# Performance work log

Measured on AMD Instinct MI355X. Metric: run time of the kernel, lower is better.

The kernel has to match this reference:

```python
import math
import jax, jax.numpy as jnp
from jax import lax
import numpy as np

D_MODEL = 2048
BATCH = 4
SEQ = 2048
DEPTH = 1

HEAD_DIM = 128
FOX_HEADS = 8
FOX_WIDTH = FOX_HEADS * HEAD_DIM
NSA_HEADS = 8
NSA_KV_GROUPS = 2
NSA_HPG = NSA_HEADS // NSA_KV_GROUPS
NSA_WIDTH = NSA_HEADS * HEAD_DIM
NSA_KV_WIDTH = NSA_KV_GROUPS * HEAD_DIM
N_NSA_BRANCHES = 3
CMP_LEN = 32
CMP_STRIDE = 16
CMP_HIDDEN = 256
SEL_LEN = 64
SEL_TOPK = 8
WINDOW = 512
REL_BUCKETS = 32
REL_MAX_DIST = 128
Q_BLOCK = 128
DEEPNORM_ALPHA = (2 * DEPTH) ** 0.25
DEEPNORM_BETA = (8 * DEPTH) ** -0.25
LN_EPS = 1e-5
NEG = -1e30

COL_LAYOUT = (
    ("fox_q", FOX_WIDTH, 1.0),
    ("fox_k", FOX_WIDTH, 1.0),
    ("fox_v", FOX_WIDTH, DEEPNORM_BETA),
    ("fox_f", FOX_HEADS, 1.0),
    ("fox_z", FOX_WIDTH, 1.0),
    ("nsa_q", NSA_WIDTH, 1.0),
    ("nsa_k_cmp", NSA_KV_WIDTH, 1.0),
    ("nsa_v_cmp", NSA_KV_WIDTH, DEEPNORM_BETA),
    ("nsa_k_sel", NSA_KV_WIDTH, 1.0),
    ("nsa_v_sel", NSA_KV_WIDTH, DEEPNORM_BETA),
    ("nsa_k_win", NSA_KV_WIDTH, 1.0),
    ("nsa_v_win", NSA_KV_WIDTH, DEEPNORM_BETA),
    ("nsa_gate", NSA_HEADS * N_NSA_BRANCHES, 1.0),
    ("nsa_z", NSA_WIDTH, 1.0),
    ("merge_a", D_MODEL, 1.0),
    ("merge_b", D_MODEL, 1.0),
)
IN_COLS = sum(c[1] for c in COL_LAYOUT)


def layer_norm(z, g, b):
    zf = z.astype(jnp.float32)
    mu = jnp.mean(zf, axis=-1, keepdims=True)
    var = jnp.mean(jnp.square(zf - mu), axis=-1, keepdims=True)
    return ((zf - mu) * lax.rsqrt(var + LN_EPS) * g + b).astype(z.dtype)


def rel_bucket(dist):
    n = jnp.maximum(dist, 0)
    exact = REL_BUCKETS // 2
    large = exact + (jnp.log(jnp.maximum(n, 1).astype(jnp.float32) / exact)
                     / math.log(REL_MAX_DIST / exact) * (REL_BUCKETS - exact)).astype(jnp.int32)
    return jnp.where(n < exact, n, jnp.minimum(large, REL_BUCKETS - 1))


def fox_attention(q, k, v, log_f):
    B, S, H, dh = q.shape
    nq = S // Q_BLOCK
    c = jnp.cumsum(log_f, axis=1).transpose(0, 2, 1)
    qb = q.reshape(B, nq, Q_BLOCK, H, dh).transpose(1, 0, 2, 3, 4)
    cb = c.reshape(B, H, nq, Q_BLOCK).transpose(2, 0, 1, 3)
    s_pos = jnp.arange(S)
    scale = dh ** -0.5

    def block(args):
        qc, cc, q0 = args
        t_pos = q0 + jnp.arange(Q_BLOCK)
        s = jnp.einsum('bqhd,bshd->bhqs', qc, k).astype(jnp.float32) * scale
        s = s + cc[..., None] - c[:, :, None, :]
        s = jnp.where(s_pos[None, :] <= t_pos[:, None], s, NEG)
        p = jax.nn.softmax(s, axis=-1).astype(v.dtype)
        return jnp.einsum('bhqs,bshd->bqhd', p, v)

    o = lax.map(block, (qb, cb, jnp.arange(nq) * Q_BLOCK))
    return o.transpose(1, 0, 2, 3, 4).reshape(B, S, H, dh)


def nsa_attention(q, kc_raw, vc_raw, ks, vs, kw, vw, gates,
                  cmp_pos_k, cmp_pos_v, cmp_wk1, cmp_wk2, cmp_wv1, cmp_wv2, rel_bias):
    B, S, H, dh = q.shape
    G, HPG = NSA_KV_GROUPS, NSA_HPG
    scale = dh ** -0.5
    qg = q.reshape(B, S, G, HPG, dh)
    t_pos = jnp.arange(S)

    n_cmp = (S - CMP_LEN) // CMP_STRIDE + 1
    cmp_start = jnp.arange(n_cmp) * CMP_STRIDE
    blk_idx = cmp_start[:, None] + jnp.arange(CMP_LEN)[None, :]

    def compress(raw, pos, w1, w2):
        blocks = raw[:, blk_idx] + pos[None, None, :, None, :]
        flat = blocks.transpose(0, 1, 3, 2, 4).reshape(B, n_cmp, G, CMP_LEN * dh)
        return jax.nn.gelu(flat @ w1) @ w2

    k_cmp = compress(kc_raw, cmp_pos_k, cmp_wk1, cmp_wk2)
    v_cmp = compress(vc_raw, cmp_pos_v, cmp_wv1, cmp_wv2)
    blk_end = cmp_start + CMP_LEN - 1
    cmask = blk_end[None, :] <= t_pos[:, None]
    cbias = rel_bias[rel_bucket(t_pos[:, None] - blk_end[None, :])]
    cbias = cbias.transpose(2, 0, 1).reshape(G, HPG, S, n_cmp)
    sc = jnp.einsum('btghd,bcgd->bghtc', qg, k_cmp).astype(jnp.float32) * scale + cbias
    sc = jnp.where(cmask, sc, NEG)
    p_cmp = jax.nn.softmax(sc, axis=-1) * cmask
    o_cmp = jnp.einsum('bghtc,bcgd->btghd', p_cmp.astype(v_cmp.dtype), v_cmp).reshape(B, S, H, dh)

    n_sel = S // SEL_LEN
    sel_start = jnp.arange(n_sel) * SEL_LEN
    overlap = ((cmp_start[:, None] < sel_start[None, :] + SEL_LEN)
               & (cmp_start[:, None] + CMP_LEN > sel_start[None, :])).astype(jnp.float32)
    imp = jnp.einsum('bgtc,cj->bgtj', jnp.sum(p_cmp, axis=2), overlap)
    cur = t_pos // SEL_LEN
    j = jnp.arange(n_sel)
    forced = (j[None, :] == 0) | (j[None, :] == cur[:, None]) | (j[None, :] == cur[:, None] - 1)
    valid = sel_start[None, :] <= t_pos[:, None]
    imp = jnp.where(valid, jnp.where(forced, -NEG, imp), NEG)
    k_top = min(SEL_TOPK, n_sel)
    _, sel_idx = lax.top_k(imp, k_top)

    nq = S // Q_BLOCK
    qb = qg.reshape(B, nq, Q_BLOCK, G, HPG, dh).transpose(1, 0, 2, 3, 4, 5)
    ib = sel_idx.reshape(B, G, nq, Q_BLOCK, k_top).transpose(2, 0, 1, 3, 4)
    ks_blk = ks.reshape(B, n_sel, SEL_LEN, G, dh).transpose(0, 3, 1, 2, 4)
    vs_blk = vs.reshape(B, n_sel, SEL_LEN, G, dh).transpose(0, 3, 1, 2, 4)
    kw_pad = jnp.pad(kw, ((0, 0), (WINDOW, 0), (0, 0), (0, 0)))
    vw_pad = jnp.pad(vw, ((0, 0), (WINDOW, 0), (0, 0), (0, 0)))
    win_len = WINDOW + Q_BLOCK
    qi = jnp.arange(Q_BLOCK)
    kj = jnp.arange(win_len)
    wdist = WINDOW + qi[:, None] - kj[None, :]
    wband = (wdist >= 0) & (wdist < WINDOW)
    wbias = rel_bias[rel_bucket(wdist)].transpose(2, 0, 1).reshape(G, HPG, Q_BLOCK, win_len)
    tbl = rel_bias.T.reshape(G, HPG, REL_BUCKETS)
    gather_blocks = jax.vmap(jax.vmap(lambda blk, idx: blk[idx]))
    group_bias = jax.vmap(jax.vmap(lambda tg, bk: tg[:, bk]), in_axes=(None, 0))

    def block(args):
        qc, ic, q0 = args
        t = q0 + qi
        kg = gather_blocks(ks_blk, ic)
        vg = gather_blocks(vs_blk, ic)
        spos = ic[..., None] * SEL_LEN + jnp.arange(SEL_LEN)
        sdist = t[None, None, :, None, None] - spos
        ss = (jnp.einsum('bqghd,bgqkld->bghqkl', qc, kg).astype(jnp.float32) * scale
              + group_bias(tbl, rel_bucket(sdist)))
        ss = jnp.where((sdist >= 0)[:, :, None], ss, NEG)
        ps = jax.nn.softmax(ss.reshape(ss.shape[:4] + (-1,)), axis=-1).reshape(ss.shape).astype(vg.dtype)
        o_s = jnp.einsum('bghqkl,bgqkld->bqghd', ps, vg)
        kwc = lax.dynamic_slice_in_dim(kw_pad, q0, win_len, axis=1)
        vwc = lax.dynamic_slice_in_dim(vw_pad, q0, win_len, axis=1)
        sw = jnp.einsum('bqghd,bsgd->bghqs', qc, kwc).astype(jnp.float32) * scale + wbias
        wmask = wband & (q0 - WINDOW + kj >= 0)[None, :]
        sw = jnp.where(wmask, sw, NEG)
        pw = jax.nn.softmax(sw, axis=-1).astype(vwc.dtype)
        o_w = jnp.einsum('bghqs,bsgd->bqghd', pw, vwc)
        return o_s, o_w

    o_sel, o_win = lax.map(block, (qb, ib, jnp.arange(nq) * Q_BLOCK))
    o_sel = o_sel.transpose(1, 0, 2, 3, 4, 5).reshape(B, S, H, dh)
    o_win = o_win.transpose(1, 0, 2, 3, 4, 5).reshape(B, S, H, dh)
    return gates[..., 0:1] * o_cmp + gates[..., 1:2] * o_sel + gates[..., 2:3] * o_win


def hybrid_layer(x, w_in, b_f, cmp_pos_k, cmp_pos_v, cmp_wk1, cmp_wk2, cmp_wv1, cmp_wv2,
                 w_a, w_b, w_o, ln_g, ln_b, rel_bias):
    B, S, _ = x.shape
    h = x @ w_in
    offsets = list(np.cumsum([c[1] for c in COL_LAYOUT])[:-1])
    (fq, fk, fv, ff, fz, nq, nkc, nvc, nks, nvs, nkw, nvw, ng, nz, ga, gb) = jnp.split(h, offsets, axis=-1)
    heads_a = lambda t: t.reshape(B, S, FOX_HEADS, HEAD_DIM)
    kv_b = lambda t: t.reshape(B, S, NSA_KV_GROUPS, HEAD_DIM)

    log_f = jax.nn.log_sigmoid((ff + b_f).astype(jnp.float32))
    o_a = fox_attention(heads_a(fq), heads_a(fk), heads_a(fv), log_f).reshape(B, S, FOX_WIDTH)
    y_a = (o_a * jax.nn.silu(fz)) @ w_a

    gates = jax.nn.sigmoid(ng.reshape(B, S, NSA_HEADS, N_NSA_BRANCHES))
    o_b = nsa_attention(nq.reshape(B, S, NSA_HEADS, HEAD_DIM), kv_b(nkc), kv_b(nvc), kv_b(nks), kv_b(nvs),
                        kv_b(nkw), kv_b(nvw), gates, cmp_pos_k, cmp_pos_v, cmp_wk1, cmp_wk2,
                        cmp_wv1, cmp_wv2, rel_bias).reshape(B, S, NSA_WIDTH)
    y_b = (o_b * jax.nn.silu(nz)) @ w_b

    merged = jax.nn.sigmoid(ga) * y_a + jax.nn.sigmoid(gb) * y_b
    return layer_norm(DEEPNORM_ALPHA * x + merged @ w_o, ln_g, ln_b)


def setup_inputs(seed: int = 0) -> dict:
    key = jax.random.key(seed)
    ks = jax.random.split(key, 16)
    f32 = jnp.float32
    col_scale = jnp.concatenate([jnp.full((c[1],), c[2], f32) for c in COL_LAYOUT])
    kdim = CMP_LEN * HEAD_DIM
    return {
        "x": jax.random.normal(ks[0], (BATCH, SEQ, D_MODEL), f32),
# ... rest of the reference not shown
```

## Files before the change

kernel.hip:

```cpp
#include <hip/hip_runtime.h>
#include <cstdio>
#include <cstdint>

namespace {
constexpr int B_ = 4, S_ = 2048, D_ = 2048, M_ = B_ * S_;
constexpr int INC = 11808;
constexpr int NCMP = 127;
constexpr float SCALE = 0.08838834764831845f;
constexpr float ALPHA = 1.189207115002721f;
constexpr int PITCH = 11776;
constexpr int H_FQ = 0, H_FK = 1024, H_FV = 2048, H_FZ = 3072, H_NQ = 4096, H_KC = 5120, H_VC = 5376, H_KS = 5632, H_VS = 5888,
              H_KW = 6144, H_VW = 6400, H_NZ = 6656, H_GA = 7680, H_GB = 9728;
constexpr size_t MiB = 1u << 20;
constexpr size_t WS_CTL = 0;
constexpr size_t WS_HB = 1 * MiB;
constexpr size_t WS_CN = 185 * MiB;
constexpr size_t WS_LOGF = 186 * MiB;
constexpr size_t WS_NGATE = 187 * MiB;
constexpr size_t WS_CC = 188 * MiB;
constexpr size_t WS_KCMP = 189 * MiB;
constexpr size_t WS_VCMP = 190 * MiB;
constexpr size_t WS_SEL = 191 * MiB;
constexpr size_t WS_OA = 192 * MiB;
constexpr size_t WS_OB = 208 * MiB;
constexpr size_t WS_MRG = 224 * MiB;
constexpr size_t WS_PC = 256 * MiB;
constexpr size_t WS_OAF = 288 * MiB;
constexpr size_t WS_OBF = 320 * MiB;
constexpr size_t WS_XB = 256 * MiB;
constexpr size_t WS_WINT = 288 * MiB;
constexpr size_t WS_T1B = 256 * MiB;
constexpr size_t WS_WABT = 352 * MiB;
constexpr size_t WS_WOT = 360 * MiB;
constexpr size_t WS_W1T = 335 * MiB;
constexpr size_t WS_W2T = 339 * MiB;
constexpr size_t WS_POSW = 340 * MiB;
constexpr size_t WS_END = 368 * MiB;

constexpr int NTHREADS = 512;
constexpr int LDS_BYTES = 147456;

typedef unsigned short bf16_t;
__device__ __forceinline__ float bf2f(bf16_t v) { return __uint_as_float((unsigned)v << 16); }
__device__ __forceinline__ bf16_t f2bf(float f) { unsigned u = __float_as_uint(f); return (bf16_t)((u + 0x7fffu + ((u >> 16) & 1u)) >> 16); }

__device__ __forceinline__ int tid_fresh(int wv) { int t = wv * 64 + (int)__builtin_amdgcn_mbcnt_hi(~0u, __builtin_amdgcn_mbcnt_lo(~0u, 0u)); asm volatile("" : "+v"(t)); return t; }
__device__ __forceinline__ int rel_bucket(int n) {
    if (n < 16) return n < 0 ? 0 : n;
    int b = 16;
    b += n >= 19; b += n >= 21; b += n >= 24; b += n >= 27; b += n >= 31; b += n >= 35; b += n >= 40; b += n >= 46;
    b += n >= 52; b += n >= 59; b += n >= 67; b += n >= 77; b += n >= 87; b += n >= 99; b += n >= 113;
    return b;
}
__device__ __forceinline__ float sigmoidf_(float v) { return 1.f / (1.f + expf(-v)); }
__device__ __forceinline__ float siluf_(float v) { return v / (1.f + expf(-v)); }
__device__ __forceinline__ float log_sigmoidf_(float v) { return fminf(v, 0.f) - log1pf(expf(-fabsf(v))); }
__device__ __forceinline__ float gelu_tanh(float v) { return 0.5f * v * (1.f + tanhf(0.7978845608028654f * (v + 0.044715f * v * v * v))); }

struct Params { const float* in[15]; float* out; unsigned char* ws; };

template <class TA> __device__ __forceinline__ float4 ld4(const TA* p);
template <> __device__ __forceinline__ float4 ld4<float>(const float* p) { return *(const float4*)p; }
template <> __device__ __forceinline__ float4 ld4<bf16_t>(const bf16_t* p) { const uint2 u = *(const uint2*)p; return make_float4(__uint_as_float(u.x << 16), __uint_as_float(u.x & 0xffff0000u), __uint_as_float(u.y << 16), __uint_as_float(u.y & 0xffff0000u)); }

template <class TA, class Epi>
__device__ __forceinline__ void gemm_naive_phase(int wv, const TA* __restrict__ A, const float* __restrict__ Bm, int lda, int ldb, int Mr, int N, int K, const Epi& epi, unsigned char* lds) {
    const int tf = tid_fresh(wv); const int half = tf >> 8, tid = tf & 255, tx = tid & 15, ty = tid >> 4;
    float (*As)[68] = (float (*)[68])(lds + half * 8704);
    float (*Bs)[68] = (float (*)[68])(lds + half * 8704 + 4352);
    const int ntn = (N + 63) / 64, nvb = (Mr / 64) * ntn, stride = gridDim.x * 2;
    const int iters = (nvb + stride - 1) / stride;
    const int ar = tid >> 2, ac = (tid & 3) * 4, br = tid >> 4, bc = (tid & 15) * 4;
    for (int it = 0; it < iters; ++it) {
        const int vb = it * stride + blockIdx.x * 2 + half;
        const bool act = vb < nvb;
        const int m0 = act ? (vb / ntn) * 64 : 0, n0 = act ? (vb % ntn) * 64 : 0;
        float acc[4][4];
#pragma unroll
        for (int i = 0; i < 4; ++i)
#pragma unroll
            for (int j = 0; j < 4; ++j) acc[i][j] = 0.f;
        for (int k0 = 0; k0 < K; k0 += 16) {
            const float4 a = ld4<TA>(A + (size_t)(m0 + ar) * lda + k0 + ac);
            As[ac + 0][ar] = a.x; As[ac + 1][ar] = a.y; As[ac + 2][ar] = a.z; As[ac + 3][ar] = a.w;
            float4 b = make_float4(0.f, 0.f, 0.f, 0.f);
            if (n0 + bc < N) b = *(const float4*)(Bm + (size_t)(k0 + br) * ldb + n0 + bc);
            *(float4*)&Bs[br][bc] = b;
            __syncthreads();
#pragma unroll
            for (int kk = 0; kk < 16; ++kk) {
                const float4 av = *(const float4*)&As[kk][ty * 4];
                const float4 bv = *(const float4*)&Bs[kk][tx * 4];
                const float aa[4] = {av.x, av.y, av.z, av.w}, bb[4] = {bv.x, bv.y, bv.z, bv.w};
#pragma unroll
                for (int i = 0; i < 4; ++i)
#pragma unroll
                    for (int j = 0; j < 4; ++j) acc[i][j] += aa[i] * bb[j];
            }
            __syncthreads();
        }
        if (act) {
#pragma unroll
            for (int i = 0; i < 4; ++i)
#pragma unroll
                for (int j = 0; j < 4; ++j) { const int n = n0 + tx * 4 + j; if (n < N) epi(m0 + ty * 4 + i, n, acc[i][j]); }
        }
    }
}
struct EpiH {
    bf16_t* HB; float* LOGF; float* NGATE; const float* b_f;
    __device__ __forceinline__ void operator()(int m, int n, float a) const {
        if (n < 3072) HB[(size_t)m * PITCH + n] = f2bf(a);
        else if (n < 3080) LOGF[(size_t)m * 8 + (n - 3072)] = log_sigmoidf_(a + b_f[n - 3072]);
        else if (n < 4104) HB[(size_t)m * PITCH + n - 8] = f2bf(siluf_(a));
        else if (n < 6664) HB[(size_t)m * PITCH + n - 8] = f2bf(a);
        else if (n < 6688) NGATE[(size_t)m * 24 + (n - 6664)] = sigmoidf_(a);
        else if (n < 7712) HB[(size_t)m * PITCH + n - 32] = f2bf(siluf_(a));
        else HB[(size_t)m * PITCH + n - 32] = f2bf(sigmoidf_(a));
    }
};
struct EpiGateA { const bf16_t* HB; float* T1; __device__ __forceinline__ void operator()(int m, int n, float a) const { T1[(size_t)m * 2048 + n] = bf2f(HB[(size_t)m * PITCH + H_GA + n]) * a; } };
struct EpiGateB { const bf16_t* HB; const float* T1; bf16_t* MRG; __device__ __forceinline__ void operator()(int m, int n, float a) const { MRG[(size_t)m * 2048 + n] = f2bf(T1[(size_t)m * 2048 + n] + bf2f(HB[(size_t)m * PITCH + H_GB + n]) * a); } };
struct EpiRes { const float* X; float* O; __device__ __forceinline__ void operator()(int m, int n, float a) const { O[(size_t)m * D_ + n] = ALPHA * X[(size_t)m * D_ + n] + a; } };

__device__ __forceinline__ void cumsum_phase(int wv, const float* __restrict__ LOGF, bf16_t* __restrict__ CN) {
    const int tx = tid_fresh(wv); const int lane = tx & 63, gw = blockIdx.x * (NTHREADS / 64) + (tx >> 6);
    if (gw >= B_ * 8) return;
    const int b = gw >> 3, h = gw & 7;
    double run = 0.0;
    for (int i = 0; i < 32; ++i) run += (double)LOGF[(size_t)(b * S_ + lane * 32 + i) * 8 + h];
    double incl = run;
#pragma unroll
    for (int o = 1; o < 64; o <<= 1) { const double v = __shfl_up(incl, o); if (lane >= o) incl += v; }
    double base = incl - run;
    for (int i = 0; i < 32; ++i) { base += (double)LOGF[(size_t)(b * S_ + lane * 32 + i) * 8 + h];         { const float v = (float)(-base * 11.313708498984761); const bf16_t h0 = f2bf(v); const float r1 = v - bf2f(h0); const bf16_t h1 = f2bf(r1); const bf16_t h2 = f2bf(r1 - bf2f(h1));
          uint4 w; w.x = (unsigned)h0 | ((unsigned)h1 << 16); w.y = (unsigned)h2; w.z = 0u; w.w = 0u; *(uint4*)(CN + ((size_t)gw * S_ + lane * 32 + i) * 8) = w; } }
}

__device__ __forceinline__ void ln_phase(int wv, float* __restrict__ X, const float* __restrict__ g, const float* __restrict__ bta, unsigned char* lds) {
    const int tx = tid_fresh(wv); const int half = tx >> 8, tid = tx & 255;
    float* red = (float*)(lds + half * 1024);
    for (int r0 = blockIdx.x * 2; r0 < M_; r0 += gridDim.x * 2) {
        float* xr = X + (size_t)(r0 + half) * D_;
        float v[8]; float s = 0.f;
#pragma unroll
        for (int i = 0; i < 8; ++i) { v[i] = xr[tid + 256 * i]; s += v[i]; }
        red[tid] = s; __syncthreads();
        for (int o = 128; o > 0; o >>= 1) { if (tid < o) red[tid] += red[tid + o]; __syncthreads(); }
        const float mean = red[0] * (1.f / D_); __syncthreads();
        float q = 0.f;
#pragma unroll
        for (int i = 0; i < 8; ++i) { v[i] -= mean; q += v[i] * v[i]; }
        red[tid] = q; __syncthreads();
        for (int o = 128; o > 0; o >>= 1) { if (tid < o) red[tid] += red[tid + o]; __syncthreads(); }
        const float rstd = rsqrtf(red[0] * (1.f / D_) + 1e-5f);
        __syncthreads();
#pragma unroll
        for (int i = 0; i < 8; ++i) xr[tid + 256 * i] = v[i] * rstd * g[tid + 256 * i] + bta[tid + 256 * i];
    }
}


namespace pg8 {
#define PG8_LAS __attribute__((address_space(3)))
typedef unsigned short bf16_t;
typedef short bf16x8 __attribute__((ext_vector_type(8)));
typedef float f32x4 __attribute__((ext_vector_type(4)));
typedef unsigned u32x4 __attribute__((ext_vector_type(4)));
constexpr int BM = 256, BK = 64, HALF = 128, HTB = HALF * BK * 2  , STAGE_BYTES = 8 * HTB, NXCD = 8, WGM = 8;

__host__ __device__ __forceinline__ int lds_byte(int r, int c) { const int st = (r >> 4) * 2 + (c >> 5), rr = r & 15, cc = c & 31, ob = rr * 64 + cc * 2; return st * 1024 + (ob ^ (((ob >> 9) & 1) << 5)); }
__host__ __device__ __forceinline__ void stage_rc(int b, int& R, int& C) { const int st = b / 1024, sb = b % 1024, swz = sb ^ (((sb >> 9) & 1) << 5); R = (st >> 1) * 16 + swz / 64; C = (st & 1) * 32 + (swz % 64) / 2; }
__host__ __device__ __forceinline__ int perm32(int rho) { const int n = rho >> 4, i = rho & 15; return 8 * (i >> 2) + 4 * n + (i & 3); }

struct Unit { int pm, pn; };
struct Gemm { const bf16_t* A; const bf16_t* Bt; int M, N, K; };

struct StaticOrder {
    int nM, nN, nwg, G, c;
    __host__ __device__ void init(int M, int N, int G_, int c_) { nM = M / BM; nN = N / BM; nwg = nM * nN; G = G_; c = c_; }
    __host__ __device__ bool next(int i, Unit& u) const {
        const long L = (long)i * G + c; if (L >= nwg) return false;
        int wgid = (int)L; { const int q = nwg / NXCD, r = nwg % NXCD, xcd = wgid % NXCD, off = wgid / NXCD; wgid = (xcd < r ? xcd * (q + 1) : r * (q + 1) + (xcd - r) * q) + off; }
        const int nig = WGM * nN, gid = wgid / nig, fm = gid * WGM, gsz = (nM - fm) < WGM ? (nM - fm) : WGM;
        u.pm = fm + ((wgid % nig) % gsz); u.pn = (wgid % nig) / gsz; return true;
    }
    __device__ __forceinline__ void a_ready(const Unit&) const {}
    __device__ __forceinline__ void done(const Unit&) const {}
};

__device__ __forceinline__ unsigned cvt_pk_bf16(float lo, float hi) { unsigned r; asm volatile("v_cvt_pk_bf16_f32 %0, %1, %2" : "=v"(r) : "v"(lo), "v"(hi)); return r; }
__device__ __forceinline__ float fast_sigmoid(float v) { return __builtin_amdgcn_rcpf(1.f + __builtin_amdgcn_exp2f(-1.4426950408889634f * v)); }
__device__ __forceinline__ f32x4 act4(f32x4 v, int act) {
    if (act == 0) return v;
    f32x4 s; s[0] = fast_sigmoid(v[0]); s[1] = fast_sigmoid(v[1]); s[2] = fast_sigmoid(v[2]); s[3] = fast_sigmoid(v[3]);
    return act == 1 ? v * s : s;
}
struct EpiH1 {
    static constexpr bool PERM = true, AFTER_DRAIN = false;
    bf16_t* HB; float* LOGF; float* NGATE; const float* b_f;
    __device__ __forceinline__ void operator()(const f32x4 (&acc)[2][2][4][2], const Unit& u, int wr, int wc, int fr, int fq) const {
        const int row0 = u.pm * BM + wr * 64 + fr;
        if (u.pn < 46) {
            const int act = ((u.pn >= 12 && u.pn < 16) || (u.pn >= 26 && u.pn < 30)) ? 1 : (u.pn >= 30 ? 2 : 0);
            const int col0 = u.pn * BM + wc * 32 + 8 * fq;
#pragma unroll
            for (int ai = 0; ai < 2; ++ai)
#pragma unroll
                for (int m = 0; m < 4; ++m) { bf16_t* rowp = HB + (size_t)(row0 + ai * HALF + m * 16) * 11776 + col0;
#pragma unroll
                    for (int bj = 0; bj < 2; ++bj) { const f32x4 v0 = act4(acc[ai][bj][m][0], act), v1 = act4(acc[ai][bj][m][1], act);
                        u32x4 w; w.x = cvt_pk_bf16(v0[0], v0[1]); w.y = cvt_pk_bf16(v0[2], v0[3]); w.z = cvt_pk_bf16(v1[0], v1[1]); w.w = cvt_pk_bf16(v1[2], v1[3]);
                        *(u32x4*)(rowp + bj * HALF) = w; } }
        } else if (wc == 0) {
// ... 140 lines not shown
            } else {
            PG8_LDB(B0, 0, 0); PG8_SCHED; PG8_LDA(At, 0, 0); PG8_STAGE(PG8_SA(1, 1), a1 + hstep, voffA);
            PG8_WAIT_L(8); PG8_BAR; PG8_WAIT_L(0); PG8_MMA(0, 0, At, B0); PG8_BAR; PG8_SCHED;
            PG8_LDB(B1, 0, 1); PG8_STAGE(PG8_SB(0, 0), b2, voffB);
            PG8_BAR; PG8_WAIT_L(0); PG8_MMA(0, 1, At, B1); PG8_BAR;
            PG8_LDA(At, 0, 1); PG8_STAGE(PG8_SA(0, 0), a2, voffA);
            PG8_BAR; PG8_WAIT_L(0); PG8_MMA(1, 0, At, B0); PG8_BAR; PG8_SCHED;
            PG8_STAGE(PG8_SB(0, 1), b2 + hstep, voffB);
            PG8_WAIT_V(6); PG8_BAR; PG8_MMA(1, 1, At, B1); PG8_BAR;
            PG8_LDB(B0, 1, 0); PG8_SCHED; PG8_LDA(At, 1, 0); PG8_STAGE(PG8_SA(0, 1), a2 + hstep, voffA);
            PG8_WAIT_L(8); PG8_BAR; PG8_WAIT_L(0); PG8_MMA(0, 0, At, B0); PG8_BAR; PG8_SCHED;
            PG8_LDB(B1, 1, 1); PG8_STAGE(PG8_SB(1, 0), b3, voffB);
            PG8_BAR; PG8_WAIT_L(0); PG8_MMA(0, 1, At, B1); PG8_BAR;
            PG8_LDA(At, 1, 1); PG8_STAGE(PG8_SA(1, 0), a3, voffA);
            PG8_BAR; PG8_WAIT_L(0); PG8_MMA(1, 0, At, B0); PG8_BAR; PG8_SCHED;
            PG8_STAGE(PG8_SB(1, 1), b3 + hstep, voffB);
            PG8_WAIT_V(6); PG8_BAR; PG8_MMA(1, 1, At, B1); PG8_BAR;
            }
        }
        if constexpr (ALIGN_EPI) { if (wr == 0) PG8_BAR; }
        if constexpr (!Epi::AFTER_DRAIN) { E(acc, cur, wr, wc, fr, fq); S.done(cur); }
        if (!has_next) break;
#pragma unroll
        for (int a = 0; a < 2; ++a)
#pragma unroll
            for (int b = 0; b < 2; ++b)
#pragma unroll
                for (int m = 0; m < 4; ++m)
#pragma unroll
                    for (int n = 0; n < 2; ++n) acc[a][b][m][n] = (f32x4){0.f, 0.f, 0.f, 0.f};
        cur = nxt; cA = nA; cB = nB; ++ui;
        if constexpr (ALIGN_EPI) { if (wr == 1) PG8_BAR; }
    }
    PG8_WAIT_V(0);
    if constexpr (!ALIGN_EPI) { if (wr == 0) PG8_BAR; }
    PG8_BAR;
    if constexpr (Epi::AFTER_DRAIN) { E.fused(acc, cur, wr, wc, fr, fq, lds, wid, lane); S.done(cur); }
#undef PG8_SA
#undef PG8_SB
#undef PG8_STAGE
#undef PG8_LDA
#undef PG8_LDB
#undef PG8_MMA
#undef PG8_WAIT_V
#undef PG8_WAIT_L
#undef PG8_BAR
#undef PG8_SCHED
}
}
__device__ __forceinline__ unsigned pk2(float lo, float hi) { return (unsigned)f2bf(lo) | ((unsigned)f2bf(hi) << 16); }
template <class CS>
__device__ __forceinline__ void transpose_item(const float* __restrict__ W, int K, int ldw, bf16_t* __restrict__ WT, int drow0, int k0, float* scr, int lane, const CS& csrc) {
    const int j = lane & 31; const int sc = csrc(j);
#pragma unroll 8
    for (int i = 0; i < 32; ++i) { const int kk = 2 * i + (lane >> 5); scr[kk * 33 + j] = sc >= 0 ? W[(size_t)(k0 + kk) * ldw + sc] : 0.f; }
    asm volatile("s_waitcnt lgkmcnt(0)" ::: "memory");
    const int c = lane & 7;
#pragma unroll
    for (int jj = 0; jj < 4; ++jj) { const int n = (lane >> 3) + 8 * jj; const float* s = scr + (8 * c) * 33 + n;
        uint4 o; o.x = pk2(s[0 * 33], s[1 * 33]); o.y = pk2(s[2 * 33], s[3 * 33]); o.z = pk2(s[4 * 33], s[5 * 33]); o.w = pk2(s[6 * 33], s[7 * 33]);
        *(uint4*)(WT + (size_t)(drow0 + n) * K + k0 + 8 * c) = o; }
    asm volatile("s_waitcnt lgkmcnt(0)" ::: "memory");
}
__device__ __forceinline__ void p0_phase(int wv, const Params& p, bf16_t* XB, bf16_t* WINT, bf16_t* WABT, bf16_t* WOT, bf16_t* W1T, bf16_t* W2T, float* POSW, unsigned char* lds) {
    const int tx = tid_fresh(wv); const int lane = tx & 63, wave = tx >> 6;
    float* scr = (float*)(lds + wave * 8704);
    const int gw = blockIdx.x * 8 + wave, NGW = gridDim.x * 8;
    constexpr int I_IN = 32 * 376, I_AB = 16 * 64, I_O = 32 * 64, I_1 = 64 * 8, I_2 = 4 * 4;
    for (int it = gw; it < I_IN + 2 * I_AB + I_O + 2 * I_1 + 2 * I_2; it += NGW) {
        int r = it;
        if (r < I_IN) { const int kb = r / 376, nb = r % 376, n0 = nb * 32;
            if (n0 < 11776) { const int s0 = n0 < 3072 ? n0 : (n0 < 6656 ? n0 + 8 : n0 + 32); transpose_item(p.in[1], 2048, INC, WINT, n0, kb * 64, scr, lane, [=](int j) { return s0 + j; }); }
            else if (n0 == 11776) transpose_item(p.in[1], 2048, INC, WINT, n0, kb * 64, scr, lane, [](int j) { return j < 8 ? 3072 + j : 6664 + (j - 8); });
            else transpose_item(p.in[1], 2048, INC, WINT, n0, kb * 64, scr, lane, [](int) { return -1; });
            continue; }
        r -= I_IN;
        if (r < I_AB) { const int kb = r / 64, n0 = (r % 64) * 32; transpose_item(p.in[9], 1024, 2048, WABT, n0, kb * 64, scr, lane, [=](int j) { return n0 + j; }); continue; }
        r -= I_AB;
        if (r < I_AB) { const int kb = r / 64, n0 = (r % 64) * 32; transpose_item(p.in[10], 1024, 2048, WABT, 2048 + n0, kb * 64, scr, lane, [=](int j) { return n0 + j; }); continue; }
        r -= I_AB;
        if (r < I_O) { const int kb = r / 64, n0 = (r % 64) * 32; transpose_item(p.in[11], 2048, 2048, WOT, n0, kb * 64, scr, lane, [=](int j) { return n0 + j; }); continue; }
        r -= I_O;
        if (r < 2 * I_1) { const int kv = r / I_1, q = r % I_1, kb = q / 8, n0 = (q % 8) * 32; transpose_item(kv ? p.in[7] : p.in[5], 4096, 256, W1T + (size_t)kv * 256 * 4096, n0, kb * 64, scr, lane, [=](int j) { return n0 + j; }); continue; }
        r -= 2 * I_1;
        { const int kv = r / I_2, q = r % I_2, kb = q / 4, n0 = (q % 4) * 32; transpose_item(kv ? p.in[8] : p.in[6], 256, 128, W2T + (size_t)kv * 128 * 256, n0, kb * 64, scr, lane, [=](int j) { return n0 + j; }); }
    }
    for (int o = gw; o < 512; o += NGW) { const int kv = o >> 8, n = o & 255; const float* pos = kv ? p.in[4] : p.in[3]; const float* w1 = kv ? p.in[7] : p.in[5];
        float a = 0.f;
        for (int kk = lane; kk < 4096; kk += 64) a += pos[kk] * w1[(size_t)kk * 256 + n];
#pragma unroll
        for (int sft = 32; sft > 0; sft >>= 1) a += __shfl_xor(a, sft);
        if (lane == 0) POSW[o] = a; }
    const float* x = p.in[0];
    for (size_t i = (size_t)blockIdx.x * NTHREADS + tx; i < (size_t)M_ * D_ / 8; i += (size_t)gridDim.x * NTHREADS) {
        const float4 a = *(const float4*)(x + i * 8), b = *(const float4*)(x + i * 8 + 4);
        uint4 o; o.x = pk2(a.x, a.y); o.y = pk2(a.z, a.w); o.z = pk2(b.x, b.y); o.w = pk2(b.z, b.w);
        *(uint4*)(XB + i * 8) = o;
    }
}


__device__ __forceinline__ void compress_fast_phase(int wv, const bf16_t* __restrict__ HB, const bf16_t* __restrict__ W1T, const bf16_t* __restrict__ W2T, const float* __restrict__ POSW,
                                                    bf16_t* __restrict__ KCMP, bf16_t* __restrict__ VCMP, unsigned char* lds) {
    typedef short bf16x8 __attribute__((ext_vector_type(8)));
    typedef float f32x16 __attribute__((ext_vector_type(16)));
    const int tid = tid_fresh(wv), lane = tid & 63, r32 = lane & 31, hi = lane >> 5, wid = wv;
    bf16_t* Hs = (bf16_t*)lds;
    for (int u = blockIdx.x; u < 64; u += gridDim.x) {
        const int kv = u & 1, g = (u >> 1) & 1, ct = (u >> 2) & 3, b = u >> 4;
        const int cl = min(ct * 32 + r32, NCMP - 1);
        const bf16_t* Ap = HB + (size_t)(b * S_ + 16 * cl) * PITCH + (kv ? H_VC : H_KC) + g * 128 + 8 * hi;
        const bf16_t* Bp = W1T + (size_t)kv * 256 * 4096 + (size_t)(wid * 32 + r32) * 4096 + 8 * hi;
        f32x16 acc = {};
        for (int l = 0; l < 32; ++l) {
            bf16x8 a[8], bq[8];
#pragma unroll
            for (int j = 0; j < 8; ++j) { a[j] = *(const bf16x8*)(Ap + (size_t)l * PITCH + j * 16); bq[j] = *(const bf16x8*)(Bp + l * 128 + j * 16); }
#pragma unroll
            for (int j = 0; j < 8; ++j) acc = __builtin_amdgcn_mfma_f32_32x32x16_bf16(a[j], bq[j], acc, 0, 0, 0);
        }
        const int n = wid * 32 + r32; const float pw = POSW[kv * 256 + n];
#pragma unroll
        for (int r = 0; r < 16; ++r) { const float v = acc[r] + pw; const float uu = 1.5957691216057308f * (v + 0.044715f * v * v * v);
            const float gl = v * __builtin_amdgcn_rcpf(1.f + __builtin_amdgcn_exp2f(-1.4426950408889634f * uu));
            Hs[((r & 3) + 8 * (r >> 2) + 4 * hi) * 264 + n] = f2bf(gl); }
        __syncthreads();
        if (wid < 4) {
            const bf16_t* B2 = W2T + (size_t)kv * 128 * 256 + (size_t)(wid * 32 + r32) * 256 + 8 * hi;
            f32x16 acc2 = {};
#pragma unroll
            for (int ks = 0; ks < 16; ++ks) { const bf16x8 a = *(const bf16x8*)(Hs + r32 * 264 + ks * 16 + 8 * hi); const bf16x8 bq = *(const bf16x8*)(B2 + ks * 16);
                acc2 = __builtin_amdgcn_mfma_f32_32x32x16_bf16(a, bq, acc2, 0, 0, 0); }
            bf16_t* out = (kv ? VCMP : KCMP) + (size_t)((b * 2 + g) * 128 + ct * 32) * 128 + wid * 32 + r32;
#pragma unroll
            for (int r = 0; r < 16; ++r) { const int row = (r & 3) + 8 * (r >> 2) + 4 * hi; out[(size_t)row * 128] = (ct * 32 + row < NCMP) ? f2bf(acc2[r]) : (bf16_t)0; }
        }
        __syncthreads();
    }
}

namespace att {
#define LAS __attribute__((address_space(3)))
typedef short bf16x8 __attribute__((ext_vector_type(8)));
typedef short s16x4 __attribute__((ext_vector_type(4)));
typedef float f32x16 __attribute__((ext_vector_type(16)));
typedef float f32x4 __attribute__((ext_vector_type(4)));
typedef unsigned u32x4 __attribute__((ext_vector_type(4)));
constexpr int QBLK = 32, KVBLK = 64;
constexpr int SHM_V = 16384, SHM_K = 16384;
constexpr int L_V = 0, L_K = 2 * SHM_V, L_WS = 65536, L_CN = L_WS + 2048, L_LUT = L_CN + 2048, L_IMPH = L_LUT + 4096, L_IMP2 = L_IMPH + 4 * 64 * 33 * 4, L_SELM = L_IMP2 + 64 * 33 * 4, L_QW = L_SELM + 256, L_END = L_QW + 64;
static_assert(L_END <= 131072, "attention LDS map");
constexpr float THR = 8.f;
constexpr float NEGINF = -__builtin_inff();

#define KSWZ(row, colB) ((row) * 256 + ((colB) ^ (((row) & 7) << 4)))
#define SBAR() __builtin_amdgcn_sched_barrier(0)
__device__ __forceinline__ int v_st(int k, int c) { const int kk = (k & ~0xC) | ((k & 4) << 1) | ((k & 8) >> 1); return ((kk >> 3) * 4 + (c >> 5)) * 512 + ((kk & 7) * 32 + (c & 31)) * 2; }
__device__ __forceinline__ int v_rd_base(int lane) { return ((lane & 3) << 3) | (((lane >> 2) & 3) << 6) | (((lane >> 4) & 1) << 5) | (((lane >> 5) & 1) << 8); }
constexpr int v_rd_off(int d0, int ks, int half) { return d0 * 512 + ks * 4096 + half * 2048; }
__device__ __forceinline__ int crow(int r, int hi) { return (r & 3) + 8 * (r >> 2) + 4 * hi; }
__device__ __forceinline__ unsigned cvtpk(float lo, float hi) { unsigned r; asm volatile("v_cvt_pk_bf16_f32 %0, %1, %2" : "=v"(r) : "v"(lo), "v"(hi)); return r; }

__device__ __forceinline__ void partialSM(f32x16& p0, f32x16& p1, float& m_reg, float& mn, float& alpha) {
    float pmax = p0[0];
#pragma unroll
    for (int r = 1; r < 16; ++r) pmax = fmaxf(pmax, p0[r]);
#pragma unroll
    for (int r = 0; r < 16; ++r) pmax = fmaxf(pmax, p1[r]);
    { auto rr = __builtin_amdgcn_permlane32_swap(__float_as_uint(pmax), __float_as_uint(pmax), false, false);
      pmax = fmaxf(__uint_as_float(rr[0]), __uint_as_float(rr[1])); }
    constexpr float C2 = 1.4426950408889634f * SCALE;
    if (__builtin_expect(__all((pmax - m_reg) * SCALE <= THR), 1)) { mn = m_reg; alpha = 1.f; }
    else { mn = fmaxf(m_reg, pmax); alpha = __builtin_amdgcn_exp2f((m_reg - mn) * C2); m_reg = mn; }
    const float mnL = -mn * C2;
#pragma unroll
    for (int r = 0; r < 16; ++r) p0[r] = fmaf(p0[r], C2, mnL);
#pragma unroll
    for (int r = 0; r < 16; ++r) p1[r] = fmaf(p1[r], C2, mnL);
#pragma unroll
    for (int r = 0; r < 16; ++r) p0[r] = __builtin_amdgcn_exp2f(p0[r]);
}
#define PK4(P, B_, OUT) do { unsigned a0 = cvtpk(P[B_+0], P[B_+1]), a1 = cvtpk(P[B_+2], P[B_+3]);                          \
        unsigned b0 = cvtpk(P[B_+4], P[B_+5]), b1 = cvtpk(P[B_+6], P[B_+7]);                                             \
        auto r0 = __builtin_amdgcn_permlane32_swap(a0, b0, false, false); auto r1 = __builtin_amdgcn_permlane32_swap(a1, b1, false, false); \
        u32x4 w = {r0[0], r1[0], r0[1], r1[1]}; OUT = *reinterpret_cast<bf16x8*>(&w); } while (0)
__device__ __forceinline__ void finishSM(f32x16& p0, f32x16& p1, float alpha, float& l_reg, bf16x8& pa0, bf16x8& pa1, bf16x8& pa2, bf16x8& pa3) {
#pragma unroll
    for (int r = 0; r < 16; ++r) p1[r] = __builtin_amdgcn_exp2f(p1[r]);
    float ps = 0;
#pragma unroll
// ... 359 lines not shown
    }
    nloc = mine > 0u ? mine : 1u; nx = cnt > 0u ? cnt : 1u;
}

__device__ __forceinline__ void xcd_barrier(const XcdBarrier& b) {
    asm volatile("s_waitcnt vmcnt(0)" ::: "memory");
    __syncthreads();
    if (threadIdx.x == 0) {
        unsigned* bar = b.bar;
        __builtin_amdgcn_s_waitcnt(0);
        unsigned nloc = b.st[0], nx = b.st[1];
        if (nloc == 0u) { xcd_barrier_complete(bar, b.x, nloc, nx); b.st[0] = nloc; b.st[1] = nx; }
        const unsigned old = xb_add(&bar[XB_XSUB(b.x)], 1u);
        const unsigned gen = old / nloc;
        if (old + 1u == (gen + 1u) * nloc) {
            __builtin_amdgcn_fence(__ATOMIC_RELEASE, "agent");
            asm volatile("s_waitcnt vmcnt(0)" ::: "memory");
            const unsigned og = xb_add(&bar[XB_TOP], 1u);
            const unsigned tg = og / nx;
            if (og + 1u == (tg + 1u) * nx) xb_add(&bar[XB_TOPGEN], 1u);
            else XB_SPIN(xb_ld(&bar[XB_TOPGEN]) == tg, bar);
            __builtin_amdgcn_fence(__ATOMIC_ACQUIRE, "agent");
            xb_add(&bar[XB_XGEN(b.x)], 1u);
            asm volatile("s_waitcnt vmcnt(0)" ::: "memory");
        } else {
            XB_SPIN(xb_ld(&bar[XB_XGEN(b.x)]) == gen, bar);
            __builtin_amdgcn_fence(__ATOMIC_ACQUIRE, "agent");
            asm volatile("s_waitcnt vmcnt(0)" ::: "memory");
        }
    }
    __syncthreads();
}


__global__ void __launch_bounds__(NTHREADS, 2) fwd_megakernel(const float* i0, const float* i1, const float* i2, const float* i3, const float* i4, const float* i5, const float* i6, const float* i7,
                                                               const float* i8, const float* i9, const float* i10, const float* i11, const float* i12, const float* i13, const float* i14,
                                                               float* out_, unsigned char* ws_) {
    Params p; p.in[0] = i0; p.in[1] = i1; p.in[2] = i2; p.in[3] = i3; p.in[4] = i4; p.in[5] = i5; p.in[6] = i6; p.in[7] = i7; p.in[8] = i8; p.in[9] = i9; p.in[10] = i10; p.in[11] = i11;
    p.in[12] = i12; p.in[13] = i13; p.in[14] = i14; p.out = out_; p.ws = ws_;
    extern __shared__ __attribute__((aligned(16))) unsigned char lds[];
    const int wv = __builtin_amdgcn_readfirstlane(threadIdx.x >> 6);
    PG8_LAS unsigned char* ldsl = (PG8_LAS unsigned char*)lds;
    volatile PG8_LAS unsigned* bst = (volatile PG8_LAS unsigned*)(ldsl + 131072 + 512);
    if (wv == 0) { bst[0] = 0u; bst[1] = 0u; }
    __syncthreads();
    XcdBarrier bar = xcd_barrier_post((unsigned*)(p.ws + WS_CTL) + 4096, bst);
#define WSP(name) size_t name##_z = 0; asm volatile("" : "+s"(name##_z)); unsigned char* name = p.ws + name##_z
    { WSP(ws); p0_phase(wv, p, (bf16_t*)(ws + WS_XB), (bf16_t*)(ws + WS_WINT), (bf16_t*)(ws + WS_WABT), (bf16_t*)(ws + WS_WOT), (bf16_t*)(ws + WS_W1T), (bf16_t*)(ws + WS_W2T), (float*)(ws + WS_POSW), lds); }
    xcd_barrier(bar);
    { WSP(ws); pg8::Gemm g{(bf16_t*)(ws + WS_XB), (bf16_t*)(ws + WS_WINT), M_, 12032, 2048}; pg8::StaticOrder S; S.init(M_, 12032, (int)gridDim.x, (int)blockIdx.x);
      pg8::EpiH1 E{(bf16_t*)(ws + WS_HB), (float*)(ws + WS_LOGF), (float*)(ws + WS_NGATE), p.in[2]};
      pg8::gemm_phase<pg8::EpiH1, pg8::StaticOrder, true, true>(wv, ldsl, g, S, E); }
    xcd_barrier(bar);
    { WSP(ws); cumsum_phase(wv, (float*)(ws + WS_LOGF), (bf16_t*)(ws + WS_CN));
      compress_fast_phase(wv, (bf16_t*)(ws + WS_HB), (bf16_t*)(ws + WS_W1T), (bf16_t*)(ws + WS_W2T), (float*)(ws + WS_POSW), (bf16_t*)(ws + WS_KCMP), (bf16_t*)(ws + WS_VCMP), lds); }
    xcd_barrier(bar);
    { WSP(ws); att::attn_phase(wv, (bf16_t*)(ws + WS_HB), (bf16_t*)(ws + WS_CN), (bf16_t*)(ws + WS_KCMP), (bf16_t*)(ws + WS_VCMP), (float*)(ws + WS_NGATE), p.in[14],
                      (float*)(ws + WS_T1B) + (size_t)blockIdx.x * 32768, (bf16_t*)(ws + WS_OA), (bf16_t*)(ws + WS_OB), (unsigned*)(ws + WS_CTL) + 64, (PG8_LAS char*)lds); }
    xcd_barrier(bar);
    { WSP(ws); pg8::Gemm g{(bf16_t*)(ws + WS_OA), (bf16_t*)(ws + WS_WABT), 2 * M_, 4096, 1024}; pg8::PairOrder S{(int)gridDim.x, (int)blockIdx.x};
      pg8::EpiMerge E{(bf16_t*)(ws + WS_HB), (pg8::u32x4*)(ws + WS_T1B), (bf16_t*)(ws + WS_MRG)};
      pg8::gemm_phase<pg8::EpiMerge, pg8::PairOrder, true, true>(wv, ldsl, g, S, E); }
    xcd_barrier(bar);
    { WSP(ws); pg8::Gemm g{(bf16_t*)(ws + WS_MRG), (bf16_t*)(ws + WS_WOT), M_, 2048, 2048}; pg8::StaticOrder S; S.init(M_, 2048, (int)gridDim.x, (int)blockIdx.x);
      pg8::EpiRes5 E{p.in[0], p.out};
      pg8::gemm_phase<pg8::EpiRes5, pg8::StaticOrder, true, true>(wv, ldsl, g, S, E); }
    xcd_barrier(bar);
    ln_phase(wv, p.out, p.in[12], p.in[13], lds);
#undef WSP
}
}

extern "C" void kernel_launch(void* const* d_in, const int* in_sizes, int n_in, void* d_out, int out_size, void* d_ws, size_t ws_size, hipStream_t stream) {
    static int grid_blocks = 0;
    if (grid_blocks == 0) {
        if (n_in != 15 || ws_size < WS_END || out_size != M_ * D_) { fprintf(stderr, "kernel_launch: unexpected shapes/ws (%d inputs, ws %zu, out %d)\n", n_in, ws_size, out_size); grid_blocks = -1; return; }
        int dev = 0, cus = 0, per_cu = 0;
        (void)hipGetDevice(&dev);
        (void)hipDeviceGetAttribute(&cus, hipDeviceAttributeMultiprocessorCount, dev);
        if (hipFuncSetAttribute((const void*)fwd_megakernel, hipFuncAttributeMaxDynamicSharedMemorySize, LDS_BYTES) != hipSuccess) { fprintf(stderr, "kernel_launch: hipFuncSetAttribute failed\n"); grid_blocks = -1; return; }
        (void)hipOccupancyMaxActiveBlocksPerMultiprocessor(&per_cu, (const void*)fwd_megakernel, NTHREADS, LDS_BYTES);
        if (per_cu < 1) { fprintf(stderr, "kernel_launch: occupancy query says %d blocks/CU\n", per_cu); grid_blocks = -1; return; }
        grid_blocks = cus;
        fprintf(stderr, "kernel_launch: %d CUs, occupancy %d/CU, grid %d, ws %zu\n", cus, per_cu, grid_blocks, ws_size);
    }
    if (grid_blocks < 0) return;
    (void)hipMemsetAsync((char*)d_ws + WS_CTL, 0, 65536, stream);
    void* ptrs[17];
    for (int i = 0; i < 15; ++i) ptrs[i] = d_in[i];
    ptrs[15] = d_out; ptrs[16] = d_ws;
    void* args[17];
    for (int i = 0; i < 17; ++i) args[i] = &ptrs[i];
    hipError_t e = hipLaunchCooperativeKernel((const void*)fwd_megakernel, dim3(grid_blocks), dim3(NTHREADS), args, LDS_BYTES, stream);
    if (e != hipSuccess) fprintf(stderr, "cooperative launch failed: %s (grid %d)\n", hipGetErrorString(e), grid_blocks);
}
```

Measured before the change: 994.7 us.

## Split compression MLP into wider hidden phase, wave-per-row LayerNorm, batched loads

The compression MLP used to run as 64 work units with a serial 32-step K loop. It is now split into a hidden-layer phase over 256 units, where the K dimension is divided across 8 waves and reduced through LDS, and a separate output phase that reads the hidden activations from a new workspace buffer. This costs one extra grid barrier. LayerNorm now processes one row per wave using float4 loads and shuffle reductions instead of LDS tree reductions with many __syncthreads. The weight transpose and the x-to-bf16 conversion batch their loads so more memory requests are in flight at once.

```diff
diff --git a/kernel.hip b/kernel.hip
--- a/kernel.hip
+++ b/kernel.hip
@@ -35,6 +35,7 @@
 constexpr size_t WS_W1T = 335 * MiB;
 constexpr size_t WS_W2T = 339 * MiB;
 constexpr size_t WS_POSW = 340 * MiB;
+constexpr size_t WS_HID = 341 * MiB;
 constexpr size_t WS_END = 368 * MiB;
 
 constexpr int NTHREADS = 512;
@@ -138,28 +139,25 @@
 }
 
 __device__ __forceinline__ void ln_phase(int wv, float* __restrict__ X, const float* __restrict__ g, const float* __restrict__ bta, unsigned char* lds) {
-    const int tx = tid_fresh(wv); const int half = tx >> 8, tid = tx & 255;
-    float* red = (float*)(lds + half * 1024);
-    for (int r0 = blockIdx.x * 2; r0 < M_; r0 += gridDim.x * 2) {
-        float* xr = X + (size_t)(r0 + half) * D_;
-        float v[8]; float s = 0.f;
-#pragma unroll
-        for (int i = 0; i < 8; ++i) { v[i] = xr[tid + 256 * i]; s += v[i]; }
-        red[tid] = s; __syncthreads();
-        for (int o = 128; o > 0; o >>= 1) { if (tid < o) red[tid] += red[tid + o]; __syncthreads(); }
-        const float mean = red[0] * (1.f / D_); __syncthreads();
-        float q = 0.f;
-#pragma unroll
-        for (int i = 0; i < 8; ++i) { v[i] -= mean; q += v[i] * v[i]; }
-        red[tid] = q; __syncthreads();
-        for (int o = 128; o > 0; o >>= 1) { if (tid < o) red[tid] += red[tid + o]; __syncthreads(); }
-        const float rstd = rsqrtf(red[0] * (1.f / D_) + 1e-5f);
-        __syncthreads();
-#pragma unroll
-        for (int i = 0; i < 8; ++i) xr[tid + 256 * i] = v[i] * rstd * g[tid + 256 * i] + bta[tid + 256 * i];
-    }
-}
-
+    const int lane = tid_fresh(wv) & 63;
+    for (int r = blockIdx.x * 8 + wv; r < M_; r += gridDim.x * 8) {
+        float4* xr = (float4*)(X + (size_t)r * D_) + lane;
+        float4 v[8]; float s = 0.f;
+#pragma unroll
+        for (int j = 0; j < 8; ++j) { v[j] = xr[64 * j]; s += (v[j].x + v[j].y) + (v[j].z + v[j].w); }
+#pragma unroll
+        for (int o = 1; o < 64; o <<= 1) s += __shfl_xor(s, o);
+        const float mean = s * (1.f / D_); float q = 0.f;
+#pragma unroll
+        for (int j = 0; j < 8; ++j) { v[j].x -= mean; v[j].y -= mean; v[j].z -= mean; v[j].w -= mean; q += (v[j].x * v[j].x + v[j].y * v[j].y) + (v[j].z * v[j].z + v[j].w * v[j].w); }
+#pragma unroll
+        for (int o = 1; o < 64; o <<= 1) q += __shfl_xor(q, o);
+        const float rstd = rsqrtf(q * (1.f / D_) + 1e-5f);
+#pragma unroll
+        for (int j = 0; j < 8; ++j) { const float4 gg = ((const float4*)g)[lane + 64 * j], bb = ((const float4*)bta)[lane + 64 * j];
+            xr[64 * j] = make_float4(v[j].x * rstd * gg.x + bb.x, v[j].y * rstd * gg.y + bb.y, v[j].z * rstd * gg.z + bb.z, v[j].w * rstd * gg.w + bb.w); }
+    }
+}
 
 namespace pg8 {
 #define PG8_LAS __attribute__((address_space(3)))
@@ -406,8 +404,12 @@
 template <class CS>
 __device__ __forceinline__ void transpose_item(const float* __restrict__ W, int K, int ldw, bf16_t* __restrict__ WT, int drow0, int k0, float* scr, int lane, const CS& csrc) {
     const int j = lane & 31; const int sc = csrc(j);
-#pragma unroll 8
-    for (int i = 0; i < 32; ++i) { const int kk = 2 * i + (lane >> 5); scr[kk * 33 + j] = sc >= 0 ? W[(size_t)(k0 + kk) * ldw + sc] : 0.f; }
+    float v[32];
+    const float* wp = W + (size_t)(k0 + (lane >> 5)) * ldw + (sc >= 0 ? sc : 0);
+#pragma unroll
+    for (int i = 0; i < 32; ++i) v[i] = wp[(size_t)(2 * i) * ldw];
+#pragma unroll
+    for (int i = 0; i < 32; ++i) scr[(2 * i + (lane >> 5)) * 33 + j] = sc >= 0 ? v[i] : 0.f;
     asm volatile("s_waitcnt lgkmcnt(0)" ::: "memory");
     const int c = lane & 7;
 #pragma unroll
@@ -446,50 +448,67 @@
         for (int sft = 32; sft > 0; sft >>= 1) a += __shfl_xor(a, sft);
         if (lane == 0) POSW[o] = a; }
     const float* x = p.in[0];
-    for (size_t i = (size_t)blockIdx.x * NTHREADS + tx; i < (size_t)M_ * D_ / 8; i += (size_t)gridDim.x * NTHREADS) {
-        const float4 a = *(const float4*)(x + i * 8), b = *(const float4*)(x + i * 8 + 4);
-        uint4 o; o.x = pk2(a.x, a.y); o.y = pk2(a.z, a.w); o.z = pk2(b.x, b.y); o.w = pk2(b.z, b.w);
-        *(uint4*)(XB + i * 8) = o;
-    }
-}
-
-
-__device__ __forceinline__ void compress_fast_phase(int wv, const bf16_t* __restrict__ HB, const bf16_t* __restrict__ W1T, const bf16_t* __restrict__ W2T, const float* __restrict__ POSW,
-                                                    bf16_t* __restrict__ KCMP, bf16_t* __restrict__ VCMP, unsigned char* lds) {
+    for (size_t i0 = ((size_t)blockIdx.x * NTHREADS + tx) * 8; i0 < (size_t)M_ * D_; i0 += (size_t)gridDim.x * NTHREADS * 8 * 4) {
+        float4 a[4], b[4];
+#pragma unroll
+        for (int u = 0; u < 4; ++u) { const size_t i = i0 + (size_t)u * gridDim.x * NTHREADS * 8; a[u] = *(const float4*)(x + i); b[u] = *(const float4*)(x + i + 4); }
+#pragma unroll
+        for (int u = 0; u < 4; ++u) { const size_t i = i0 + (size_t)u * gridDim.x * NTHREADS * 8;
+            uint4 o; o.x = pk2(a[u].x, a[u].y); o.y = pk2(a[u].z, a[u].w); o.z = pk2(b[u].x, b[u].y); o.w = pk2(b[u].z, b[u].w);
+            *(uint4*)(XB + i) = o; }
+    }
+}
+
+__device__ __forceinline__ void compress_hidden_phase(int wv, const bf16_t* __restrict__ HB, const bf16_t* __restrict__ W1T, const float* __restrict__ POSW, bf16_t* __restrict__ HID, unsigned char* lds) {
+    typedef short bf16x8 __attribute__((ext_vector_type(8)));
+    typedef float f32x16 __attribute__((ext_vector_type(16)));
+    typedef float f32x4 __attribute__((ext_vector_type(4)));
+    const int tid = tid_fresh(wv), lane = tid & 63, r32 = lane & 31, hi = lane >> 5, wid = wv;
+    PG8_LAS float* red = (PG8_LAS float*)(PG8_LAS unsigned char*)lds;
+    for (int u = blockIdx.x; u < 256; u += gridDim.x) {
+        const int kv = u & 1, g = (u >> 1) & 1, ct = (u >> 2) & 3, nq = (u >> 4) & 3, b = u >> 6;
+        const int cl = min(ct * 32 + r32, NCMP - 1);
+        const bf16_t* Ap = HB + (size_t)(b * S_ + 16 * cl + 4 * wid) * PITCH + (kv ? H_VC : H_KC) + g * 128 + 8 * hi;
+        const bf16_t* Bp = W1T + (size_t)kv * 256 * 4096 + (size_t)(nq * 64 + r32) * 4096 + (4 * wid) * 128 + 8 * hi;
+        f32x16 acc0 = {}, acc1 = {};
+#pragma unroll
+        for (int l = 0; l < 4; ++l) {
+            bf16x8 a[8], b0[8], b1[8];
+#pragma unroll
+            for (int j = 0; j < 8; ++j) { a[j] = *(const bf16x8*)(Ap + (size_t)l * PITCH + j * 16); b0[j] = *(const bf16x8*)(Bp + l * 128 + j * 16); b1[j] = *(const bf16x8*)(Bp + (size_t)32 * 4096 + l * 128 + j * 16); }
+#pragma unroll
+            for (int j = 0; j < 8; ++j) { acc0 = __builtin_amdgcn_mfma_f32_32x32x16_bf16(a[j], b0[j], acc0, 0, 0, 0); acc1 = __builtin_amdgcn_mfma_f32_32x32x16_bf16(a[j], b1[j], acc1, 0, 0, 0); }
+        }
+#pragma unroll
+        for (int r = 0; r < 16; ++r) { red[((wid * 2 + 0) * 16 + r) * 64 + lane] = acc0[r]; red[((wid * 2 + 1) * 16 + r) * 64 + lane] = acc1[r]; }
+        __syncthreads();
+#pragma unroll
+        for (int i = 0; i < 4; ++i) { const int e = tid + 512 * i, t = e >> 10, r = (e >> 6) & 15, ln = e & 63;
+            float s = 0.f;
+#pragma unroll
+            for (int w = 0; w < 8; ++w) s += red[w * 2048 + e];
+            const int row = (r & 3) + 8 * (r >> 2) + 4 * (ln >> 5), n = nq * 64 + t * 32 + (ln & 31);
+            const float v = s + POSW[kv * 256 + n]; const float uu = 1.5957691216057308f * (v + 0.044715f * v * v * v);
+            const float gl = v * __builtin_amdgcn_rcpf(1.f + __builtin_amdgcn_exp2f(-1.4426950408889634f * uu));
+            HID[((size_t)((kv * 4 + b) * 2 + g) * 128 + ct * 32 + row) * 256 + n] = f2bf(gl); }
+        __syncthreads();
+    }
+}
+__device__ __forceinline__ void compress_out_phase(int wv, const bf16_t* __restrict__ HID, const bf16_t* __restrict__ W2T, bf16_t* __restrict__ KCMP, bf16_t* __restrict__ VCMP) {
     typedef short bf16x8 __attribute__((ext_vector_type(8)));
     typedef float f32x16 __attribute__((ext_vector_type(16)));
     const int tid = tid_fresh(wv), lane = tid & 63, r32 = lane & 31, hi = lane >> 5, wid = wv;
-    bf16_t* Hs = (bf16_t*)lds;
+    if (wid >= 4) return;
     for (int u = blockIdx.x; u < 64; u += gridDim.x) {
         const int kv = u & 1, g = (u >> 1) & 1, ct = (u >> 2) & 3, b = u >> 4;
-        const int cl = min(ct * 32 + r32, NCMP - 1);
-        const bf16_t* Ap = HB + (size_t)(b * S_ + 16 * cl) * PITCH + (kv ? H_VC : H_KC) + g * 128 + 8 * hi;
-        const bf16_t* Bp = W1T + (size_t)kv * 256 * 4096 + (size_t)(wid * 32 + r32) * 4096 + 8 * hi;
-        f32x16 acc = {};
-        for (int l = 0; l < 32; ++l) {
-            bf16x8 a[8], bq[8];
-#pragma unroll
-            for (int j = 0; j < 8; ++j) { a[j] = *(const bf16x8*)(Ap + (size_t)l * PITCH + j * 16); bq[j] = *(const bf16x8*)(Bp + l * 128 + j * 16); }
-#pragma unroll
-            for (int j = 0; j < 8; ++j) acc = __builtin_amdgcn_mfma_f32_32x32x16_bf16(a[j], bq[j], acc, 0, 0, 0);
-        }
-        const int n = wid * 32 + r32; const float pw = POSW[kv * 256 + n];
-#pragma unroll
-        for (int r = 0; r < 16; ++r) { const float v = acc[r] + pw; const float uu = 1.5957691216057308f * (v + 0.044715f * v * v * v);
-            const float gl = v * __builtin_amdgcn_rcpf(1.f + __builtin_amdgcn_exp2f(-1.4426950408889634f * uu));
-            Hs[((r & 3) + 8 * (r >> 2) + 4 * hi) * 264 + n] = f2bf(gl); }
-        __syncthreads();
-        if (wid < 4) {
-            const bf16_t* B2 = W2T + (size_t)kv * 128 * 256 + (size_t)(wid * 32 + r32) * 256 + 8 * hi;
-            f32x16 acc2 = {};
-#pragma unroll
-            for (int ks = 0; ks < 16; ++ks) { const bf16x8 a = *(const bf16x8*)(Hs + r32 * 264 + ks * 16 + 8 * hi); const bf16x8 bq = *(const bf16x8*)(B2 + ks * 16);
-                acc2 = __builtin_amdgcn_mfma_f32_32x32x16_bf16(a, bq, acc2, 0, 0, 0); }
-            bf16_t* out = (kv ? VCMP : KCMP) + (size_t)((b * 2 + g) * 128 + ct * 32) * 128 + wid * 32 + r32;
-#pragma unroll
-            for (int r = 0; r < 16; ++r) { const int row = (r & 3) + 8 * (r >> 2) + 4 * hi; out[(size_t)row * 128] = (ct * 32 + row < NCMP) ? f2bf(acc2[r]) : (bf16_t)0; }
-        }
-        __syncthreads();
+        const bf16_t* A2 = HID + ((size_t)((kv * 4 + b) * 2 + g) * 128 + ct * 32 + r32) * 256 + 8 * hi;
+        const bf16_t* B2 = W2T + (size_t)kv * 128 * 256 + (size_t)(wid * 32 + r32) * 256 + 8 * hi;
+        f32x16 acc2 = {};
+#pragma unroll
+        for (int ks = 0; ks < 16; ++ks) acc2 = __builtin_amdgcn_mfma_f32_32x32x16_bf16(*(const bf16x8*)(A2 + ks * 16), *(const bf16x8*)(B2 + ks * 16), acc2, 0, 0, 0);
+        bf16_t* out = (kv ? VCMP : KCMP) + (size_t)((b * 2 + g) * 128 + ct * 32) * 128 + wid * 32 + r32;
+#pragma unroll
+        for (int r = 0; r < 16; ++r) { const int row = (r & 3) + 8 * (r >> 2) + 4 * hi; out[(size_t)row * 128] = (ct * 32 + row < NCMP) ? f2bf(acc2[r]) : (bf16_t)0; }
     }
 }
 
@@ -955,8 +974,10 @@
       pg8::EpiH1 E{(bf16_t*)(ws + WS_HB), (float*)(ws + WS_LOGF), (float*)(ws + WS_NGATE), p.in[2]};
       pg8::gemm_phase<pg8::EpiH1, pg8::StaticOrder, true, true>(wv, ldsl, g, S, E); }
     xcd_barrier(bar);
-    { WSP(ws); cumsum_phase(wv, (float*)(ws + WS_LOGF), (bf16_t*)(ws + WS_CN));
-      compress_fast_phase(wv, (bf16_t*)(ws + WS_HB), (bf16_t*)(ws + WS_W1T), (bf16_t*)(ws + WS_W2T), (float*)(ws + WS_POSW), (bf16_t*)(ws + WS_KCMP), (bf16_t*)(ws + WS_VCMP), lds); }
+    { WSP(ws); compress_hidden_phase(wv, (bf16_t*)(ws + WS_HB), (bf16_t*)(ws + WS_W1T), (float*)(ws + WS_POSW), (bf16_t*)(ws + WS_HID), lds);
+      cumsum_phase(wv, (float*)(ws + WS_LOGF), (bf16_t*)(ws + WS_CN)); }
+    xcd_barrier(bar);
+    { WSP(ws); compress_out_phase(wv, (bf16_t*)(ws + WS_HID), (bf16_t*)(ws + WS_W2T), (bf16_t*)(ws + WS_KCMP), (bf16_t*)(ws + WS_VCMP)); }
     xcd_barrier(bar);
     { WSP(ws); att::attn_phase(wv, (bf16_t*)(ws + WS_HB), (bf16_t*)(ws + WS_CN), (bf16_t*)(ws + WS_KCMP), (bf16_t*)(ws + WS_VCMP), (float*)(ws + WS_NGATE), p.in[14],
                       (float*)(ws + WS_T1B) + (size_t)blockIdx.x * 32768, (bf16_t*)(ws + WS_OA), (bf16_t*)(ws + WS_OB), (unsigned*)(ws + WS_CTL) + 64, (PG8_LAS char*)lds); }
```

Measured after the change: 825.8 us. 17.0% less time.
